# Optimization experiments

Hardware: AMD Instinct MI355X
Metric: run time of the kernel (lower is better)

The kernel has to match this reference:

```python
"""Hybrid bidirectional encoder layer (Griffin-style parallel gated branches).

Inputs:
  x   (BATCH, SEQ, D_MODEL) float32 residual stream
  mem (BATCH, N_MEM, D_MODEL) float32 fixed memory tokens
  per-layer parameters stacked over a leading DEPTH axis, plus final norm gain.
Output:
  (BATCH, SEQ, D_MODEL) float32

Per layer:
  h += W_out( sig(g_a) * Up_a(GQA(qk-rmsnorm, 2-D axial rotary)) + sig(g_p) * Up_p(MultiScalePool) )
  h += CrossAttn(rmsnorm(h), rmsnorm(mem))
  h += W2 relu(W1 rmsnorm(h))^2
then a final RMSNorm.
"""
import jax, jax.numpy as jnp
from jax import lax
import numpy as np

D_MODEL = 1024
BATCH = 16
SEQ = 2048
DEPTH = 1

N_MEM = 256
GRID_W = 64
HEAD_DIM = 64
N_Q_HEADS = D_MODEL // 128
N_KV_HEADS = N_Q_HEADS // 4
Q_PER_KV = N_Q_HEADS // N_KV_HEADS
ATTN_WIDTH = N_Q_HEADS * HEAD_DIM
KV_WIDTH = N_KV_HEADS * HEAD_DIM
POOL_WINDOWS = (2, 4, 8, 16)
N_POOL_GROUPS = len(POOL_WINDOWS)
POOL_WIDTH = D_MODEL // 2
POOL_GROUP = POOL_WIDTH // N_POOL_GROUPS
N_BRANCHES = 2
IN_WIDTH = ATTN_WIDTH + 2 * KV_WIDTH + POOL_WIDTH + N_BRANCHES * D_MODEL
Q_BLOCK = 128
ROPE_THETA = 10000.0
ROPE_AXIS_DIM = HEAD_DIM // 2
ROPE_FREQS = ROPE_AXIS_DIM // 2
N_X_HEADS = 4
X_HEAD_DIM = D_MODEL // N_X_HEADS
D_FF = 4 * D_MODEL
EPS = 1e-6


def rmsnorm(x, g):
    xf = x.astype(jnp.float32)
    y = xf * lax.rsqrt(jnp.mean(xf * xf, axis=-1, keepdims=True) + EPS)
    return (y * g.astype(jnp.float32)).astype(x.dtype)


def axial_rope_tables(seq_len):
    rows = seq_len // GRID_W
    row = jnp.repeat(jnp.arange(rows), GRID_W)
    col = jnp.tile(jnp.arange(GRID_W), rows)
    inv = ROPE_THETA ** (-jnp.arange(0, ROPE_AXIS_DIM, 2, dtype=jnp.float32) / ROPE_AXIS_DIM)
    ang = jnp.stack([row, col], axis=1).astype(jnp.float32)[:, :, None] * inv
    return jnp.cos(ang)[:, None, :, None, :], jnp.sin(ang)[:, None, :, None, :]


def apply_rope(x, cos, sin):
    b, s, h, _ = x.shape
    xr = x.reshape(b, s, h, 2, 2, ROPE_FREQS).astype(jnp.float32)
    rot = jnp.stack([-xr[..., 1, :], xr[..., 0, :]], axis=-2)
    return (xr * cos + rot * sin).reshape(x.shape).astype(x.dtype)


def gqa_block_attention(q, k, v):
    b, s, kvh, g, hd = q.shape
    nb = s // Q_BLOCK
    qb = q.reshape(b, nb, Q_BLOCK, kvh, g, hd).transpose(1, 0, 2, 3, 4, 5)
    scale = HEAD_DIM ** -0.5

    def one_block(q_blk):
        sc = jnp.einsum('bqkgd,bskd->bkgqs', q_blk, k).astype(jnp.float32) * scale
        p = jax.nn.softmax(sc, axis=-1).astype(v.dtype)
        return jnp.einsum('bkgqs,bskd->bqkgd', p, v)

    o = lax.map(one_block, qb)
    return o.transpose(1, 0, 2, 3, 4, 5).reshape(b, s, kvh * g * hd)


def multiscale_pool(u):
    b, s, ng, c = u.shape
    uf = u.astype(jnp.float32)
    csum = jnp.concatenate([jnp.zeros((b, 1, ng, c), jnp.float32), jnp.cumsum(uf, axis=1)], axis=1)
    t = jnp.arange(s)
    outs = []
    for gi, w in enumerate(POOL_WINDOWS):
        lo = jnp.clip(t - w // 2, 0, s)
        hi = jnp.clip(t + (w - w // 2), 0, s)
        win_sum = csum[:, hi, gi] - csum[:, lo, gi]
        cnt = (hi - lo).astype(jnp.float32)[None, :, None]
        outs.append(win_sum / cnt - uf[:, :, gi])
    return jnp.stack(outs, axis=2).astype(u.dtype)


def setup_inputs(seed: int = 0) -> dict:
    key = jax.random.key(seed)
    ks = jax.random.split(key, 24)
    f32 = jnp.float32

    def w(k, shape, fan_in):
        return jax.random.normal(k, shape, f32) * (fan_in ** -0.5)

    def gain(k, shape):
        return 1.0 + 0.02 * jax.random.normal(k, shape, f32)

    L = DEPTH
    return {
        "x": jax.random.normal(ks[0], (BATCH, SEQ, D_MODEL), f32),
        "mem": jax.random.normal(ks[1], (BATCH, N_MEM, D_MODEL), f32),
        "g_mix": gain(ks[2], (L, D_MODEL)),
        "w_in": w(ks[3], (L, D_MODEL, IN_WIDTH), D_MODEL),
        "b_gate": 0.01 * jax.random.normal(ks[4], (L, N_BRANCHES * D_MODEL), f32),
        "g_q": gain(ks[5], (L, HEAD_DIM)),
        "g_k": gain(ks[6], (L, HEAD_DIM)),
        "w_attn_up": w(ks[7], (L, ATTN_WIDTH, D_MODEL), ATTN_WIDTH),
        "pool_w": w(ks[8], (L, N_POOL_GROUPS, POOL_GROUP, POOL_GROUP), POOL_GROUP),
        "pool_scale": gain(ks[9], (L, POOL_WIDTH)),
        "w_pool_up": w(ks[10], (L, POOL_WIDTH, D_MODEL), POOL_WIDTH),
        "w_out": w(ks[11], (L, D_MODEL, D_MODEL), D_MODEL),
        "g_cross": gain(ks[12], (L, D_MODEL)),
        "g_mem": gain(ks[13], (L, D_MODEL)),
        "w_xq": w(ks[14], (L, D_MODEL, D_MODEL), D_MODEL),
        "w_xkv": w(ks[15], (L, D_MODEL, 2 * D_MODEL), D_MODEL),
        "w_xo": w(ks[16], (L, D_MODEL, D_MODEL), D_MODEL),
        "g_ffn": gain(ks[17], (L, D_MODEL)),
        "w_ff1": w(ks[18], (L, D_MODEL, D_FF), D_MODEL),
        "w_ff2": w(ks[19], (L, D_FF, D_MODEL), D_FF),
        "g_final": gain(ks[20], (D_MODEL,)),
    }


def reference(x, mem, g_mix, w_in, b_gate, g_q, g_k, w_attn_up, pool_w, pool_scale, w_pool_up,
              w_out, g_cross, g_mem, w_xq, w_xkv, w_xo, g_ffn, w_ff1, w_ff2, g_final):
    b, s, d = x.shape
    m_len = mem.shape[1]
    cos, sin = axial_rope_tables(s)
    h = x
    for l in range(DEPTH):
        n1 = rmsnorm(h, g_mix[l])
        proj = n1 @ w_in[l]
        q, k, v, u, gates = jnp.split(
            proj,
            np.cumsum([ATTN_WIDTH, KV_WIDTH, KV_WIDTH, POOL_WIDTH]).tolist(),
            axis=-1)
        q = rmsnorm(q.reshape(b, s, N_Q_HEADS, HEAD_DIM), g_q[l])
        k = rmsnorm(k.reshape(b, s, N_KV_HEADS, HEAD_DIM), g_k[l])
        q = apply_rope(q, cos, sin).reshape(b, s, N_KV_HEADS, Q_PER_KV, HEAD_DIM)
        k = apply_rope(k, cos, sin)
        v = v.reshape(b, s, N_KV_HEADS, HEAD_DIM)
        a = gqa_block_attention(q, k, v) @ w_attn_up[l]
        pooled = multiscale_pool(u.reshape(b, s, N_POOL_GROUPS, POOL_GROUP))
        pm = jnp.einsum('bsgc,gcd->bsgd', pooled, pool_w[l]).reshape(b, s, POOL_WIDTH)
        p = (pm * pool_scale[l]) @ w_pool_up[l]
        gt = jax.nn.sigmoid(gates + b_gate[l])
        g_a, g_p = jnp.split(gt, 2, axis=-1)
        h = h + (g_a * a + g_p * p) @ w_out[l]

        n2 = rmsnorm(h, g_cross[l])
        mn = rmsnorm(mem, g_mem[l])
        xq = (n2 @ w_xq[l]).reshape(b, s, N_X_HEADS, X_HEAD_DIM)
        xk, xv = jnp.split((mn @ w_xkv[l]).reshape(b, m_len, 2, N_X_HEADS, X_HEAD_DIM), 2, axis=2)
        xk, xv = xk[:, :, 0], xv[:, :, 0]
        sc = jnp.einsum('bshd,bmhd->bhsm', xq, xk).astype(jnp.float32) * (X_HEAD_DIM ** -0.5)
        pr = jax.nn.softmax(sc, axis=-1).astype(xv.dtype)
        xo = jnp.einsum('bhsm,bmhd->bshd', pr, xv).reshape(b, s, d)
        h = h + xo @ w_xo[l]

        n3 = rmsnorm(h, g_ffn[l])
        h = h + jnp.square(jax.nn.relu(n3 @ w_ff1[l])) @ w_ff2[l]
    return rmsnorm(h, g_final)
```

## Files before the change

### kernel.hip

```cpp
#include <hip/hip_runtime.h>
#include <hip/hip_cooperative_groups.h>
#include <hip/hip_bf16.h>
#include <cstdio>
#include <cstdint>
#include <cmath>
namespace cg = cooperative_groups;

#ifndef MK_PER_PHASE
#define MK_PER_PHASE 0
#endif

constexpr int DM = 1024, NB = 16, SEQ = 2048, TOK = NB * SEQ, NMEM = 256, MTOK = NB * NMEM;
constexpr int INW = 3328, DFF = 4096;
constexpr float EPS = 1e-6f;
constexpr float LOG2E = 1.4426950408889634f;
constexpr float QSCALE = 0.125f * LOG2E;
constexpr float XSCALE = 0.0625f * LOG2E;

namespace pg8 {
#define PG8_LAS __attribute__((address_space(3)))
typedef unsigned short bf16_t;
typedef short bf16x8 __attribute__((ext_vector_type(8)));
typedef float f32x4 __attribute__((ext_vector_type(4)));
typedef float f32x2 __attribute__((ext_vector_type(2)));
// ... 124 lines not shown
                for (int ai = 0; ai < 2; ++ai)
#pragma unroll
                    for (int m = 0; m < 4; ++m) { bf16_t* rowp = Gt + (size_t)(u.pm * BM + ai * HALF + wr * 64 + m * 16 + fr) * 2048 + gc0;
#pragma unroll
                        for (int bj = 0; bj < 2; ++bj)
#pragma unroll
                            for (int n = 0; n < 2; ++n) { f32x4 z = acc[ai][bj][m][n] + bv[bj][n]; f32x4 s;
#pragma unroll
                                for (int j = 0; j < 4; ++j) { const float zz = fminf(fmaxf(z[j], -30.f), 30.f); s[j] = __builtin_amdgcn_rcpf(1.0f + __builtin_amdgcn_exp2f(-zz * LOG2E)); }
                                u32x2 w; w.x = pk_bf16(s[0], s[1]); w.y = pk_bf16(s[2], s[3]); *(u32x2*)(rowp + bj * HALF + n * 16) = w; }
                        PG8_FENCE(); }
            }
        } else if (u.id == 1) {
            store_tile_bf16_np(acc, XK + (size_t)u.pm * BM * 1024 + u.pn * 256, 1024, wr, wc, fr, fq);
        } else {
            store_tile_bf16_np(acc, XVT + (size_t)u.pm * BM * 4096 + u.pn * 256, 4096, wr, wc, fr, fq);
        }
    }
};

struct EpiMix {
    static constexpr bool PERM = true, AFTER_DRAIN = false, HAS_MID = true;
    const bf16_t* Gt; bf16_t* MIX;
    __device__ __forceinline__ void mid(Acc& acc, const Unit& u, int wr, int wc, int fr, int fq) const { PG8_OPAQUE(fr);
#pragma unroll
        for (int ai = 0; ai < 2; ++ai)
#pragma unroll
            for (int m = 0; m < 4; ++m) { const bf16_t* grow = Gt + (size_t)(u.pm * BM + ai * HALF + wr * 64 + m * 16 + fr) * 2048 + u.pn * 256 + wc * 32 + 8 * fq;
#pragma unroll
                for (int bj = 0; bj < 2; ++bj) { const u32x4 ga = *(const u32x4*)(grow + bj * HALF), gp = *(const u32x4*)(grow + 1024 + bj * HALF);
                    f32x4 r0, r1;
                    r0[0] = bf_lo(ga.x) * __builtin_amdgcn_rcpf(bf_lo(gp.x)); r0[1] = bf_hi(ga.x) * __builtin_amdgcn_rcpf(bf_hi(gp.x));
                    r0[2] = bf_lo(ga.y) * __builtin_amdgcn_rcpf(bf_lo(gp.y)); r0[3] = bf_hi(ga.y) * __builtin_amdgcn_rcpf(bf_hi(gp.y));
                    r1[0] = bf_lo(ga.z) * __builtin_amdgcn_rcpf(bf_lo(gp.z)); r1[1] = bf_hi(ga.z) * __builtin_amdgcn_rcpf(bf_hi(gp.z));
                    r1[2] = bf_lo(ga.w) * __builtin_amdgcn_rcpf(bf_lo(gp.w)); r1[3] = bf_hi(ga.w) * __builtin_amdgcn_rcpf(bf_hi(gp.w));
                    acc[ai][bj][m][0] *= r0; acc[ai][bj][m][1] *= r1; }
                PG8_FENCE(); }
    }
    __device__ __forceinline__ void operator()(Acc& acc, const Unit& u, int wr, int wc, int fr, int fq, PG8_LAS float*, int) const { PG8_OPAQUE(fr);
#pragma unroll
        for (int ai = 0; ai < 2; ++ai)
#pragma unroll
            for (int m = 0; m < 4; ++m) { const size_t ro = (size_t)(u.pm * BM + ai * HALF + wr * 64 + m * 16 + fr); const int co = u.pn * 256 + wc * 32 + 8 * fq;
#pragma unroll
                for (int bj = 0; bj < 2; ++bj) { const u32x4 gp = *(const u32x4*)(Gt + ro * 2048 + 1024 + co + bj * HALF);
                    const f32x4 a = acc[ai][bj][m][0], b = acc[ai][bj][m][1]; u32x4 w;
                    w.x = pk_bf16(a[0] * bf_lo(gp.x), a[1] * bf_hi(gp.x)); w.y = pk_bf16(a[2] * bf_lo(gp.y), a[3] * bf_hi(gp.y));
                    w.z = pk_bf16(b[0] * bf_lo(gp.z), b[1] * bf_hi(gp.z)); w.w = pk_bf16(b[2] * bf_lo(gp.w), b[3] * bf_hi(gp.w));
                    *(u32x4*)(MIX + ro * 1024 + co + bj * HALF) = w; }
                PG8_FENCE(); }
    }
};

template <bool WRITE_HB> struct EpiRes {
    static constexpr bool PERM = false, AFTER_DRAIN = false, HAS_MID = false;
    const float* base; float* out; bf16_t* HB; float* SS;
    __device__ __forceinline__ void mid(Acc&, const Unit&, int, int, int, int) const {}
    __device__ __forceinline__ void operator()(Acc& acc, const Unit& u, int wr, int wc, int fr, int fq, PG8_LAS float*, int) const { PG8_OPAQUE(fr);
        const int col0 = u.pn * BM + wc * 32 + 4 * fq;
#pragma unroll
        for (int ai = 0; ai < 2; ++ai)
#pragma unroll
            for (int m = 0; m < 4; ++m) { const size_t row = (size_t)(u.pm * BM + ai * HALF + wr * 64 + m * 16 + fr); const size_t off = row * 1024 + col0; float ss = 0.f;
#pragma unroll
                for (int bj = 0; bj < 2; ++bj)
#pragma unroll
                    for (int n = 0; n < 2; ++n) { const f32x4 bs = *(const f32x4*)(base + off + bj * HALF + n * 16); const f32x4 h = bs + acc[ai][bj][m][n];
                        *(f32x4*)(out + off + bj * HALF + n * 16) = h; ss += (h[0] * h[0] + h[1] * h[1]) + (h[2] * h[2] + h[3] * h[3]);
                        if (WRITE_HB) { u32x2 w; w.x = pk_bf16(h[0], h[1]); w.y = pk_bf16(h[2], h[3]); *(u32x2*)(HB + off + bj * HALF + n * 16) = w; } }
                ss += __shfl_xor(ss, 16); ss += __shfl_xor(ss, 32);
                if (fq == 0) SS[row * 16 + u.pn * 4 + wc] = ss;
                PG8_FENCE(); }
    }
};

template <int ACT> struct EpiRowScale {
    static constexpr bool PERM = true, AFTER_DRAIN = false, HAS_MID = false;
    const float* SS; bf16_t* O; int ldc; float scale;
    __device__ __forceinline__ void mid(Acc&, const Unit&, int, int, int, int) const {}
    __device__ __forceinline__ void operator()(Acc& acc, const Unit& u, int wr, int wc, int fr, int fq, PG8_LAS float*, int) const { PG8_OPAQUE(fr);
#pragma unroll
        for (int ai = 0; ai < 2; ++ai)
#pragma unroll
            for (int m = 0; m < 4; ++m) { const size_t row = (size_t)(u.pm * BM + ai * HALF + wr * 64 + m * 16 + fr);
                const f32x4 p4 = *(const f32x4*)(SS + row * 16 + 4 * fq); float s = (p4[0] + p4[1]) + (p4[2] + p4[3]); s += __shfl_xor(s, 16); s += __shfl_xor(s, 32);
                const float rs = __builtin_amdgcn_rsqf(s * (1.0f / 1024.0f) + EPS) * scale;
                bf16_t* rowp = O + row * ldc + u.pn * 256 + wc * 32 + 8 * fq;
#pragma unroll
                for (int bj = 0; bj < 2; ++bj) { f32x4 a = acc[ai][bj][m][0] * rs, b = acc[ai][bj][m][1] * rs;
                    if (ACT == 1) {
#pragma unroll
                        for (int j = 0; j < 4; ++j) { const float x = fmaxf(a[j], 0.f), y = fmaxf(b[j], 0.f); a[j] = x * x; b[j] = y * y; } }
                    u32x4 w; w.x = pk_bf16(a[0], a[1]); w.y = pk_bf16(a[2], a[3]); w.z = pk_bf16(b[0], b[1]); w.w = pk_bf16(b[2], b[3]);
                    *(u32x4*)(rowp + bj * HALF) = w; }
                PG8_FENCE(); }
    }
};

struct EpiPlain {
    static constexpr bool PERM = true, AFTER_DRAIN = false, HAS_MID = false;
    bf16_t* O; int ldc;
    __device__ __forceinline__ void mid(Acc&, const Unit&, int, int, int, int) const {}
    __device__ __forceinline__ void operator()(Acc& acc, const Unit& u, int wr, int wc, int fr, int fq, PG8_LAS float*, int) const { PG8_OPAQUE(fr);
#pragma unroll
        for (int ai = 0; ai < 2; ++ai)
#pragma unroll
            for (int m = 0; m < 4; ++m) { bf16_t* rowp = O + (size_t)(u.pm * BM + ai * HALF + wr * 64 + m * 16 + fr) * ldc + u.pn * 256 + wc * 32 + 8 * fq;
#pragma unroll
                for (int bj = 0; bj < 2; ++bj) { const f32x4 a = acc[ai][bj][m][0], b = acc[ai][bj][m][1];
                    u32x4 w; w.x = pk_bf16(a[0], a[1]); w.y = pk_bf16(a[2], a[3]); w.z = pk_bf16(b[0], b[1]); w.w = pk_bf16(b[2], b[3]);
                    *(u32x4*)(rowp + bj * HALF) = w; } }
    }
};

struct EpiSoftmax {
    static constexpr bool PERM = true, AFTER_DRAIN = false, HAS_MID = false;
    bf16_t* P;
    __device__ __forceinline__ void mid(Acc&, const Unit&, int, int, int, int) const {}
    __device__ __forceinline__ void operator()(Acc& acc, const Unit& u, int wr, int wc, int fr, int fq, PG8_LAS float* xch, int) const { PG8_OPAQUE(fr);
        PG8_LAS float* xmax = xch; PG8_LAS float* xsum = xch + 1024;
#pragma unroll
        for (int ai = 0; ai < 2; ++ai)
// ... 357 lines not shown
    for(int r=0;r<16;++r){const int orow=crow(r,hi);
      #pragma unroll
      for(int d0=0;d0<2;++d0)stg[orow*64+d0*32+r32]=__float2bfloat16(o[d0][r]*rli[r]);}
    asm volatile("s_waitcnt lgkmcnt(0)":::"memory");
    #pragma unroll
    for(int i=0;i<4;++i){const int row=i*8+(lane>>3),ch=lane&7; const u32x4 v=*(const u32x4*)(stg+row*64+ch*8); ATTN_STORE16(Ow+(long)row*OP+ch*8,v);} }
  asm volatile("s_waitcnt lgkmcnt(0)\n\ts_barrier":::"memory");
  #undef DMA_K
  #undef DMA_V
  #undef CMASK
  #undef START
  #undef RESC
  #undef ROT
}
constexpr int ATTN_LDS_BYTES=LDS_BYTES;
template<int THRL=8> __device__ __forceinline__ void attn_phase(char*lds,const bf16*Q,const bf16*K,const bf16*V,bf16*O,int vcu,int G){
  for(int u=vcu;u<BATCH*NHEAD*(SEQ/QB);u+=G){ const int grp=u>>5, r=u&31; const int b=grp>>1, kvh=grp&1, hq=r>>3, qb=r&7; attn_unit<THRL>(b,kvh*4+hq,qb,Q,K,V,O,lds); }
}
#undef SBAR
#undef WAIT_BAR
}

constexpr size_t MiB = 1u << 20;
constexpr size_t WS_CTL = 0, CTL_ZERO_BYTES = 16384;
constexpr size_t WS_ROPE = 1 * MiB, WS_SS = 2 * MiB;
constexpr size_t WS_WIN = 4 * MiB, WS_WXKV = 11 * MiB, WS_WCAT = 15 * MiB, WS_WOUT = 17 * MiB, WS_WXQ = 19 * MiB, WS_WXO = 21 * MiB, WS_WFF1 = 23 * MiB, WS_WFF2 = 31 * MiB;
constexpr size_t WS_MN = 40 * MiB, WS_XK = 48 * MiB, WS_XVT = 56 * MiB, WS_HB = 64 * MiB;
constexpr size_t WS_R1 = 128 * MiB;
constexpr size_t WS_R2 = 192 * MiB;
constexpr size_t WS_R3 = 256 * MiB;
constexpr size_t WS_G = 320 * MiB;
constexpr size_t WS_F = 128 * MiB;
constexpr size_t WS_END = 448 * MiB;

constexpr int NWAVES = 8;
constexpr int RING_BYTES = 131072, XCH_OFF = RING_BYTES, MISC_OFF = XCH_OFF + 8192, LDS_BYTES = 147456;
#define GAS __attribute__((address_space(1)))
#define LAS __attribute__((address_space(3)))
typedef unsigned short bf16;
typedef unsigned v4u __attribute__((ext_vector_type(4)));
typedef float f32x4 __attribute__((ext_vector_type(4)));

__device__ __forceinline__ unsigned f2bf(float f) { unsigned u = __builtin_bit_cast(unsigned, f); return (u + 0x7fffu + ((u >> 16) & 1u)) >> 16; }
__device__ __forceinline__ unsigned pk2(float lo, float hi) { return f2bf(lo) | (f2bf(hi) << 16); }
__device__ __forceinline__ float wave_sum(float v) {
#pragma unroll
    for (int o = 1; o < 64; o <<= 1) v += __shfl_xor(v, o);
    return v;
}
#define LDS_WAIT() asm volatile("s_waitcnt lgkmcnt(0)" ::: "memory")

__device__ __forceinline__ void p0_transpose_item(const float* W, int ldw, bf16* WT, int ldt, LAS float* scr, int item, int nblk, int lane, const float* gk) {
    const int kb = item / nblk, nb = item % nblk, k0 = 64 * kb, n0 = 32 * nb;
#pragma unroll 8
    for (int i = 0; i < 32; ++i) { const int kk = 2 * i + (lane >> 5); float v = W[(size_t)(k0 + kk) * ldw + n0 + (lane & 31)]; if (gk) v *= gk[k0 + kk]; scr[kk * 33 + (lane & 31)] = v; }
    LDS_WAIT(); asm volatile("" ::: "memory");
    const int c = lane & 7;
#pragma unroll
    for (int j = 0; j < 4; ++j) { const int n = (lane >> 3) + 8 * j; const LAS float* s = scr + (8 * c) * 33 + n;
        v4u o; o.x = pk2(s[0 * 33], s[1 * 33]); o.y = pk2(s[2 * 33], s[3 * 33]); o.z = pk2(s[4 * 33], s[5 * 33]); o.w = pk2(s[6 * 33], s[7 * 33]);
        *(v4u*)(WT + (size_t)(n0 + n) * ldt + k0 + 8 * c) = o; }
    LDS_WAIT(); asm volatile("" ::: "memory");
}
__device__ __forceinline__ void rms_row_to_bf16(const float* xrow, const float* g, bf16* orow, int lane) {
    const f32x4* xr = (const f32x4*)xrow + lane; const f32x4* gr = (const f32x4*)g + lane;
    f32x4 v[4]; float s = 0.f;
#pragma unroll
    for (int j = 0; j < 4; ++j) { v[j] = xr[64 * j]; s += (v[j].x * v[j].x + v[j].y * v[j].y) + (v[j].z * v[j].z + v[j].w * v[j].w); }
    const float rs = 1.0f / sqrtf(wave_sum(s) * (1.f / 1024.f) + EPS);
    unsigned long long* o8 = (unsigned long long*)orow + lane;
#pragma unroll
    for (int j = 0; j < 4; ++j) { const f32x4 gg = gr[64 * j]; o8[64 * j] = (unsigned long long)pk2(v[j].x * rs * gg.x, v[j].y * rs * gg.y) | ((unsigned long long)pk2(v[j].z * rs * gg.z, v[j].w * rs * gg.w) << 32); }
}

typedef GAS unsigned gu32;
#define RLX_AGENT __ATOMIC_RELAXED, __HIP_MEMORY_SCOPE_AGENT
#define XB_TMO      128
#define XB_XCNT(j)  (256  + 64 * (j))
#define XB_XSUB(j)  (1280 + 64 * (j))
#define XB_XGEN(j)  (2304 + 64 * (j))
#define XB_TOP      3328
#define XB_TOPGEN   3392
#define XCD_BAR_WORDS 3456
#define XB_SPIN_CAP (1u << 18)

__device__ __forceinline__ unsigned xb_ld(unsigned* p)              { return __hip_atomic_load(p, __ATOMIC_RELAXED, __HIP_MEMORY_SCOPE_AGENT); }
__device__ __forceinline__ unsigned xb_add(unsigned* p, unsigned v) { return __hip_atomic_fetch_add(p, v, __ATOMIC_RELAXED, __HIP_MEMORY_SCOPE_AGENT); }
__device__ __forceinline__ unsigned xb_xcc_id() { return (unsigned)__builtin_amdgcn_s_getreg((3 << 11) | 20) & 0xFu; }
#define XB_SPIN(cond, bar) do { unsigned _sp = 0; while (cond) { __builtin_amdgcn_s_sleep(1); \
    if ((++_sp & 255u) == 0u) { if (xb_ld(&(bar)[XB_TMO])) break; if (_sp > XB_SPIN_CAP) { atomicAdd(&(bar)[XB_TMO], 1u); break; } } } } while (0)

struct XcdBarrier {
    unsigned* bar; unsigned x;
    volatile LAS unsigned* st;
};

__device__ __forceinline__ XcdBarrier xcd_barrier_post(unsigned* bar, volatile LAS unsigned* st) {
    XcdBarrier b; b.bar = bar; b.x = xb_xcc_id(); b.st = st;
    if (threadIdx.x == 0) (void)xb_add(&bar[XB_XCNT(b.x)], 1u);
    return b;
}
__device__ __forceinline__ void xcd_barrier_complete(unsigned* bar, unsigned x, unsigned& nloc, unsigned& nx) {
    const unsigned G = gridDim.x * gridDim.y * gridDim.z;
    unsigned sum, cnt, mine, sp = 0u;
    for (;;) {
        sum = 0u; cnt = 0u; mine = 0u;
#pragma unroll
        for (unsigned j = 0; j < 16; ++j) { const unsigned c = xb_ld(&bar[XB_XCNT(j)]); sum += c; cnt += (c > 0u) ? 1u : 0u; mine = (j == x) ? c : mine; }
        if (sum == G) break;
        __builtin_amdgcn_s_sleep(1);
        if ((++sp & 255u) == 0u) { if (xb_ld(&bar[XB_TMO])) break; if (sp > XB_SPIN_CAP) { atomicAdd(&bar[XB_TMO], 1u); break; } }
    }
    nloc = mine > 0u ? mine : 1u; nx = cnt > 0u ? cnt : 1u;
}

__device__ __forceinline__ void xcd_barrier(const XcdBarrier& b) {
    asm volatile("s_waitcnt vmcnt(0)" ::: "memory");
    __syncthreads();
    if (threadIdx.x == 0) {
        unsigned* bar = b.bar;
        __builtin_amdgcn_s_waitcnt(0);
        unsigned nloc = b.st[0], nx = b.st[1];
        if (nloc == 0u) { xcd_barrier_complete(bar, b.x, nloc, nx); b.st[0] = nloc; b.st[1] = nx; }
        const unsigned old = xb_add(&bar[XB_XSUB(b.x)], 1u);
        const unsigned gen = old / nloc;
// ... 18 lines not shown

struct Args {
    const float* in[21]; float* out; unsigned char* ws; int ph_lo, ph_hi;
};
enum { I_X = 0, I_MEM, I_GMIX, I_WIN, I_BGATE, I_GQ, I_GK, I_WATTN, I_POOLW, I_PSCALE, I_WPOOL, I_WOUT, I_GCROSS, I_GMEM, I_WXQ, I_WXKV, I_WXO, I_GFFN, I_WFF1, I_WFF2, I_GFINAL };
constexpr int N_PHASES = 12;

__global__ void __launch_bounds__(NWAVES * 64, 2) mega_fwd(Args args) {
    extern __shared__ __attribute__((aligned(16))) unsigned char lds[];
    LAS unsigned char* ldsp = (LAS unsigned char*)lds;
    LAS float* xch = (LAS float*)(ldsp + XCH_OFF);
    const int tid = threadIdx.x, lane = tid & 63, wave = __builtin_amdgcn_readfirstlane(tid >> 6);
    const int G = gridDim.x; const int bx = blockIdx.x;
    const int vcu = (G % 8 == 0) ? (bx % 8) * (G / 8) + bx / 8 : bx;
    unsigned char* ws = args.ws;
    const int lo = args.ph_lo, hi = args.ph_hi;
    bf16* Win_t = (bf16*)(ws + WS_WIN); bf16* Wxkv_t = (bf16*)(ws + WS_WXKV); bf16* Wcat_t = (bf16*)(ws + WS_WCAT); bf16* Wout_t = (bf16*)(ws + WS_WOUT);
    bf16* Wxq_t = (bf16*)(ws + WS_WXQ); bf16* Wxo_t = (bf16*)(ws + WS_WXO); bf16* Wff1_t = (bf16*)(ws + WS_WFF1); bf16* Wff2_t = (bf16*)(ws + WS_WFF2);
    float* ROPE = (float*)(ws + WS_ROPE); float* SS = (float*)(ws + WS_SS);
    bf16* MNb = (bf16*)(ws + WS_MN); bf16* XK = (bf16*)(ws + WS_XK); bf16* XVT = (bf16*)(ws + WS_XVT); bf16* HB = (bf16*)(ws + WS_HB);
    bf16* N1 = (bf16*)(ws + WS_R1); bf16* AP = (bf16*)(ws + WS_R1); bf16* Pm = (bf16*)(ws + WS_R1);
    bf16* Qb = (bf16*)(ws + WS_R2); bf16* Kb = (bf16*)(ws + WS_R2 + 32 * MiB); bf16* Vb = (bf16*)(ws + WS_R2 + 40 * MiB); bf16* MIX = (bf16*)(ws + WS_R2); bf16* XO = (bf16*)(ws + WS_R2);
    bf16* Ub = (bf16*)(ws + WS_R3); bf16* XQ = (bf16*)(ws + WS_R3);
    bf16* Gt = (bf16*)(ws + WS_G); bf16* Fb = (bf16*)(ws + WS_F);
    float* OUT = args.out;

    volatile LAS unsigned* MISC = (volatile LAS unsigned*)(ldsp + MISC_OFF);
    if (tid < 32) MISC[tid] = 0u;
    __syncthreads();
    XcdBarrier bar; bar.bar = (unsigned*)(ws + WS_CTL); bar.x = 0; bar.st = nullptr;
    if (!MK_PER_PHASE) bar = xcd_barrier_post((unsigned*)(ws + WS_CTL), MISC + 8);
    if (hi > 1000) cg::this_grid().sync();
#ifndef PHASE_MASK
#define PHASE_MASK 0xFFF
#endif
#define IN(k) (((PHASE_MASK >> (k)) & 1) && lo <= (k) && (k) < hi)
#ifndef REPEAT_MASK
#define REPEAT_MASK 0
#endif
#ifndef EXTRA_SYNCS
#define EXTRA_SYNCS 0
#endif
#define PHASE(k) if (IN(k)) for (int rep_ = 0; rep_ <= ((REPEAT_MASK >> (k)) & 1); ++rep_)
#define REP_SYNC() do { if (rep_) xcd_barrier(bar); } while (0)
#define SEAM(k) do { if (IN(k) && IN((k) + 1)) { xcd_barrier(bar); } } while (0)
    const int gw = vcu * NWAVES + wave, NGW = G * NWAVES;

    PHASE(0) { REP_SYNC();
        LAS float* scr = (LAS float*)(ldsp + wave * 16384);
        constexpr int I0 = 16 * 104, I1 = 16 * 64, I2 = 8 * 32, I3 = 16 * 32, I4 = 16 * 32, I5 = 16 * 32, I6 = 16 * 128, I7 = 64 * 32, IFOLD = 1024;
        constexpr int NITEMS = I0 + I1 + I2 + I3 + I4 + I5 + I6 + I7 + IFOLD;
        for (int it = gw; it < NITEMS; it += NGW) {
            int r = it;
            if (r < I0) { p0_transpose_item(args.in[I_WIN], INW, Win_t, 1024, scr, r, 104, lane, nullptr); continue; } r -= I0;
            if (r < I1) { p0_transpose_item(args.in[I_WXKV], 2048, Wxkv_t, 1024, scr, r, 64, lane, nullptr); continue; } r -= I1;
            if (r < I2) { p0_transpose_item(args.in[I_WATTN], 1024, Wcat_t, 1024, scr, r, 32, lane, nullptr); continue; } r -= I2;
            if (r < I3) { p0_transpose_item(args.in[I_WOUT], 1024, Wout_t, 1024, scr, r, 32, lane, nullptr); continue; } r -= I3;
            if (r < I4) { p0_transpose_item(args.in[I_WXQ], 1024, Wxq_t, 1024, scr, r, 32, lane, args.in[I_GCROSS]); continue; } r -= I4;
            if (r < I5) { p0_transpose_item(args.in[I_WXO], 1024, Wxo_t, 1024, scr, r, 32, lane, nullptr); continue; } r -= I5;
            if (r < I6) { p0_transpose_item(args.in[I_WFF1], 4096, Wff1_t, 1024, scr, r, 128, lane, args.in[I_GFFN]); continue; } r -= I6;
            if (r < I7) { p0_transpose_item(args.in[I_WFF2], 1024, Wff2_t, 4096, scr, r, 32, lane, nullptr); continue; } r -= I7;
            {
                const int g = r >> 8, cb = (r >> 4) & 15, nb = r & 15, n = nb * 64 + lane, c0 = cb * 8;
                const float* pw = args.in[I_POOLW] + (size_t)g * 128 * 128 + (size_t)c0 * 128; const float* ps = args.in[I_PSCALE] + g * 128; const float* wp = args.in[I_WPOOL] + (size_t)g * 128 * 1024 + n;
                float a[8];
#pragma unroll
                for (int cc = 0; cc < 8; ++cc) a[cc] = 0.f;
                for (int d = 0; d < 128; ++d) { const float w = wp[(size_t)d * 1024] * ps[d];
#pragma unroll
                    for (int cc = 0; cc < 8; ++cc) a[cc] += pw[cc * 128 + d] * w; }
                v4u o; o.x = pk2(a[0], a[1]); o.y = pk2(a[2], a[3]); o.z = pk2(a[4], a[5]); o.w = pk2(a[6], a[7]);
                *(v4u*)(Wcat_t + (size_t)n * 1024 + 512 + g * 128 + c0) = o;
            }
        }
        {
            const int gt = vcu * NWAVES * 64 + tid;
            if (gt < 1024) { const int pos = gt >> 4, f = gt & 15; const float inv = exp2f(-(float)f * (13.287712379549449f / 16.0f));
                const float ang = (float)pos * inv; float rev = ang * 0.15915494309189535f; rev -= floorf(rev);
                ROPE[gt] = __builtin_amdgcn_cosf(rev); ROPE[1024 + gt] = __builtin_amdgcn_sinf(rev); }
        }
        for (int m = gw; m < TOK + MTOK; m += NGW) {
            if (m < TOK) rms_row_to_bf16(args.in[I_X] + (size_t)m * DM, args.in[I_GMIX], N1 + (size_t)m * DM, lane);
            else rms_row_to_bf16(args.in[I_MEM] + (size_t)(m - TOK) * DM, args.in[I_GMEM], MNb + (size_t)(m - TOK) * DM, lane);
        }
    }
    SEAM(0);

    PHASE(1) { REP_SYNC();
        typedef pg8::ProbP1<(long)WS_R1, (long)WS_WIN, (long)WS_MN, (long)WS_WXKV> P1; P1 S; S.ws = (const char*)ws; S.G = G; S.c = bx; S.K = 1024; S.lda = 1024; S.ldb = 1024; S.mid = -1;
        pg8::EpiP1 E{Qb, Kb, Vb, Ub, Gt, XK, XVT, args.in[I_BGATE], args.in[I_GQ], args.in[I_GK], ROPE};
        pg8::gemm_phase<pg8::EpiP1, P1, true, true>(ldsp, xch, S, E);
    }
    SEAM(1);

    PHASE(2) { REP_SYNC();
        attn_body::attn_phase((char*)lds, (const attn_body::bf16*)Qb, (const attn_body::bf16*)Kb, (const attn_body::bf16*)Vb, (attn_body::bf16*)AP, vcu, G);
        const int grp = lane >> 4, hw = 1 << grp;
        for (int t = gw; t < TOK; t += NGW) {
            const int s = t & (SEQ - 1); const int lo_s = max(s - hw, 0), hi_s = min(s + hw, SEQ);
            const bf16* ub = Ub + (size_t)(t - s) * 512 + lane * 8;
            float a[8];
#pragma unroll
            for (int j = 0; j < 8; ++j) a[j] = 0.f;
            for (int ss = lo_s; ss < hi_s; ++ss) { const v4u w = *(const v4u*)(ub + (size_t)ss * 512);
                a[0] += pg8::bf_lo(w.x); a[1] += pg8::bf_hi(w.x); a[2] += pg8::bf_lo(w.y); a[3] += pg8::bf_hi(w.y); a[4] += pg8::bf_lo(w.z); a[5] += pg8::bf_hi(w.z); a[6] += pg8::bf_lo(w.w); a[7] += pg8::bf_hi(w.w); }
            const v4u w = *(const v4u*)(ub + (size_t)s * 512); const float ic = 1.0f / (float)(hi_s - lo_s);
            v4u o; o.x = pk2(a[0] * ic - pg8::bf_lo(w.x), a[1] * ic - pg8::bf_hi(w.x)); o.y = pk2(a[2] * ic - pg8::bf_lo(w.y), a[3] * ic - pg8::bf_hi(w.y));
            o.z = pk2(a[4] * ic - pg8::bf_lo(w.z), a[5] * ic - pg8::bf_hi(w.z)); o.w = pk2(a[6] * ic - pg8::bf_lo(w.w), a[7] * ic - pg8::bf_hi(w.w));
            *(v4u*)(AP + (size_t)t * 1024 + 512 + lane * 8) = o;
        }
    }
    SEAM(2);

    PHASE(3) { REP_SYNC();
        pg8::ProbMN S = pg8::make_plain(AP, Wcat_t, TOK, 1024, 1024, G, bx); S.mid = 8;
        pg8::EpiMix E{Gt, MIX};
        pg8::gemm_phase<pg8::EpiMix, pg8::ProbMN, true, true>(ldsp, xch, S, E);
    }
    SEAM(3);

    PHASE(4) { REP_SYNC();
        pg8::ProbMN S = pg8::make_plain(MIX, Wout_t, TOK, 1024, 1024, G, bx);
        pg8::EpiRes<true> E{args.in[I_X], OUT, HB, SS};
        pg8::gemm_phase<pg8::EpiRes<true>, pg8::ProbMN, true, true>(ldsp, xch, S, E);
    }
    SEAM(4);

    PHASE(5) { REP_SYNC();
        pg8::ProbMN S = pg8::make_plain(HB, Wxq_t, TOK, 1024, 1024, G, bx);
        pg8::EpiRowScale<0> E{SS, XQ, 1024, XSCALE};
        pg8::gemm_phase<pg8::EpiRowScale<0>, pg8::ProbMN, true, true>(ldsp, xch, S, E);
    }
    SEAM(5);

    PHASE(6) { REP_SYNC();
        pg8::ProbMN S; S.A = XQ; S.B = XK; S.nM = TOK / 256; S.nN = 4; S.G = G; S.c = bx; S.K = 256; S.lda = 1024; S.ldb = 1024; S.mid = -1;
        S.a_pm = 256L * 1024; S.a_pn = 256; S.b_pb = 256L * 1024; S.b_pn = 256;
        pg8::EpiSoftmax E{Pm};
        pg8::gemm_phase<pg8::EpiSoftmax, pg8::ProbMN, true, true>(ldsp, xch, S, E);
    }
    SEAM(6);

    PHASE(7) { REP_SYNC();
        pg8::ProbMN S; S.A = Pm; S.B = XVT; S.nM = TOK / 256; S.nN = 4; S.G = G; S.c = bx; S.K = 256; S.lda = 1024; S.ldb = 4096; S.mid = -1;
        S.a_pm = 256L * 1024; S.a_pn = 256; S.b_pb = 256; S.b_pn = 256L * 4096;
        pg8::EpiPlain E{XO, 1024};
        pg8::gemm_phase<pg8::EpiPlain, pg8::ProbMN, true, true>(ldsp, xch, S, E);
    }
    SEAM(7);

    PHASE(8) { REP_SYNC();
        pg8::ProbMN S = pg8::make_plain(XO, Wxo_t, TOK, 1024, 1024, G, bx);
        pg8::EpiRes<true> E{OUT, OUT, HB, SS};
        pg8::gemm_phase<pg8::EpiRes<true>, pg8::ProbMN, true, true>(ldsp, xch, S, E);
    }
    SEAM(8);

    PHASE(9) { REP_SYNC();
        pg8::ProbMN S = pg8::make_plain(HB, Wff1_t, TOK, 4096, 1024, G, bx);
        pg8::EpiRowScale<1> E{SS, Fb, 4096, 1.0f};
        pg8::gemm_phase<pg8::EpiRowScale<1>, pg8::ProbMN, true, true>(ldsp, xch, S, E);
    }
    SEAM(9);

    PHASE(10) { REP_SYNC();
        pg8::ProbMN S = pg8::make_plain(Fb, Wff2_t, TOK, 1024, 4096, G, bx);
        pg8::EpiRes<false> E{OUT, OUT, HB, SS};
        pg8::gemm_phase<pg8::EpiRes<false>, pg8::ProbMN, true, true>(ldsp, xch, S, E);
    }
    SEAM(10);

    PHASE(11) { REP_SYNC();
        const f32x4* gr = (const f32x4*)args.in[I_GFINAL] + lane;
        for (int m = gw; m < TOK; m += NGW) {
            f32x4* xr = (f32x4*)(OUT + (size_t)m * DM) + lane;
            float s = (lane < 16) ? SS[(size_t)m * 16 + lane] : 0.f; s = wave_sum(s);
            const float rs = 1.0f / sqrtf(s * (1.f / 1024.f) + EPS);
#pragma unroll
            for (int j = 0; j < 4; ++j) { f32x4 v = xr[64 * j]; const f32x4 gg = gr[64 * j]; v = v * rs * gg; xr[64 * j] = v; }
        }
    }
    for (int e_ = 0; e_ < EXTRA_SYNCS; ++e_) xcd_barrier(bar);
#undef IN
#undef SEAM
}

extern "C" void kernel_launch(void* const* d_in, const int* in_sizes, int n_in, void* d_out, int out_size, void* d_ws, size_t ws_size, hipStream_t stream) {
    static int grid = 0;
    if (grid == 0) {
        if (n_in != 21 || in_sizes[0] != TOK * DM || out_size != TOK * DM || ws_size < WS_END) {
            fprintf(stderr, "kernel_launch: unexpected shapes: n_in %d in0 %d out %d ws %zu (need >= %zu)\n", n_in, n_in > 0 ? in_sizes[0] : -1, out_size, ws_size, (size_t)WS_END); grid = -1; return; }
        int dev = 0, cus = 0, per_cu = 0;
        if (hipGetDevice(&dev) != hipSuccess || hipDeviceGetAttribute(&cus, hipDeviceAttributeMultiprocessorCount, dev) != hipSuccess) { grid = -1; return; }
        if (hipFuncSetAttribute((const void*)mega_fwd, hipFuncAttributeMaxDynamicSharedMemorySize, LDS_BYTES) != hipSuccess) { fprintf(stderr, "kernel_launch: hipFuncSetAttribute failed\n"); grid = -1; return; }
        if (hipOccupancyMaxActiveBlocksPerMultiprocessor(&per_cu, (const void*)mega_fwd, NWAVES * 64, LDS_BYTES) != hipSuccess || per_cu < 1) { fprintf(stderr, "kernel_launch: occupancy query says %d\n", per_cu); per_cu = 1; }
        (void)hipGetLastError();
        grid = cus * per_cu;
    }
    if (grid < 0) return;
    if (hipMemsetAsync((char*)d_ws + WS_CTL, 0, CTL_ZERO_BYTES, stream) != hipSuccess) { fprintf(stderr, "kernel_launch: memset failed\n"); return; }
    Args a{};
    for (int i = 0; i < 21; ++i) a.in[i] = (const float*)d_in[i];
    a.out = (float*)d_out; a.ws = (unsigned char*)d_ws;
#if MK_PER_PHASE
    for (int p = 0; p < N_PHASES; ++p) { a.ph_lo = p; a.ph_hi = p + 1; hipLaunchKernelGGL(mega_fwd, dim3(grid), dim3(NWAVES * 64), LDS_BYTES, stream, a); }
#else
    a.ph_lo = 0; a.ph_hi = N_PHASES;
    void* kargs[] = {&a};
    hipError_t e = hipLaunchCooperativeKernel((const void*)mega_fwd, dim3(grid), dim3(NWAVES * 64), kargs, LDS_BYTES, stream);
    if (e != hipSuccess) fprintf(stderr, "kernel_launch: cooperative launch failed: %s (grid %d)\n", hipGetErrorString(e), grid);
#endif
}
```

Baseline: 1.664 ms.

## Keep residual stream in bf16, slide pooling windows, batch rmsnorm rows, reorder fold work

```diff
diff --git a/kernel.hip b/kernel.hip
--- a/kernel.hip
+++ b/kernel.hip
@@ -200,22 +200,24 @@
     }
 };
 
-template <bool WRITE_HB> struct EpiRes {
-    static constexpr bool PERM = false, AFTER_DRAIN = false, HAS_MID = false;
-    const float* base; float* out; bf16_t* HB; float* SS;
+template <int MODE> struct EpiRes {
+    static constexpr bool PERM = true, AFTER_DRAIN = false, HAS_MID = false;
+    const float* basef; bf16_t* HB; float* SS;
     __device__ __forceinline__ void mid(Acc&, const Unit&, int, int, int, int) const {}
-    __device__ __forceinline__ void operator()(Acc& acc, const Unit& u, int wr, int wc, int fr, int fq, PG8_LAS float*, int) const { PG8_OPAQUE(fr);
-        const int col0 = u.pn * BM + wc * 32 + 4 * fq;
+    __device__ __forceinline__ void operator()(Acc& acc, const Unit& u, int wr, int wc, int fr, int fq, PG8_LAS float*, int) const {
+        const int col0 = u.pn * BM + wc * 32 + 8 * fq;
 #pragma unroll
         for (int ai = 0; ai < 2; ++ai)
 #pragma unroll
             for (int m = 0; m < 4; ++m) { const size_t row = (size_t)(u.pm * BM + ai * HALF + wr * 64 + m * 16 + fr); const size_t off = row * 1024 + col0; float ss = 0.f;
 #pragma unroll
-                for (int bj = 0; bj < 2; ++bj)
-#pragma unroll
-                    for (int n = 0; n < 2; ++n) { const f32x4 bs = *(const f32x4*)(base + off + bj * HALF + n * 16); const f32x4 h = bs + acc[ai][bj][m][n];
-                        *(f32x4*)(out + off + bj * HALF + n * 16) = h; ss += (h[0] * h[0] + h[1] * h[1]) + (h[2] * h[2] + h[3] * h[3]);
-                        if (WRITE_HB) { u32x2 w; w.x = pk_bf16(h[0], h[1]); w.y = pk_bf16(h[2], h[3]); *(u32x2*)(HB + off + bj * HALF + n * 16) = w; } }
+                for (int bj = 0; bj < 2; ++bj) { f32x4 b0, b1;
+                    if (MODE == 0) { b0 = *(const f32x4*)(basef + off + bj * HALF); b1 = *(const f32x4*)(basef + off + bj * HALF + 4); }
+                    else { const u32x4 w = *(const u32x4*)(HB + off + bj * HALF); b0 = (f32x4){bf_lo(w.x), bf_hi(w.x), bf_lo(w.y), bf_hi(w.y)}; b1 = (f32x4){bf_lo(w.z), bf_hi(w.z), bf_lo(w.w), bf_hi(w.w)}; }
+                    const f32x4 h0 = b0 + acc[ai][bj][m][0], h1 = b1 + acc[ai][bj][m][1];
+                    ss += (h0[0] * h0[0] + h0[1] * h0[1]) + (h0[2] * h0[2] + h0[3] * h0[3]) + (h1[0] * h1[0] + h1[1] * h1[1]) + (h1[2] * h1[2] + h1[3] * h1[3]);
+                    u32x4 o; o.x = pk_bf16(h0[0], h0[1]); o.y = pk_bf16(h0[2], h0[3]); o.z = pk_bf16(h1[0], h1[1]); o.w = pk_bf16(h1[2], h1[3]);
+                    *(u32x4*)(HB + off + bj * HALF) = o; }
                 ss += __shfl_xor(ss, 16); ss += __shfl_xor(ss, 32);
                 if (fq == 0) SS[row * 16 + u.pn * 4 + wc] = ss;
                 PG8_FENCE(); }
@@ -679,7 +681,7 @@
 
 __device__ __forceinline__ void p0_transpose_item(const float* W, int ldw, bf16* WT, int ldt, LAS float* scr, int item, int nblk, int lane, const float* gk) {
     const int kb = item / nblk, nb = item % nblk, k0 = 64 * kb, n0 = 32 * nb;
-#pragma unroll 8
+#pragma unroll 16
     for (int i = 0; i < 32; ++i) { const int kk = 2 * i + (lane >> 5); float v = W[(size_t)(k0 + kk) * ldw + n0 + (lane & 31)]; if (gk) v *= gk[k0 + kk]; scr[kk * 33 + (lane & 31)] = v; }
     LDS_WAIT(); asm volatile("" ::: "memory");
     const int c = lane & 7;
@@ -689,15 +691,22 @@
         *(v4u*)(WT + (size_t)(n0 + n) * ldt + k0 + 8 * c) = o; }
     LDS_WAIT(); asm volatile("" ::: "memory");
 }
-__device__ __forceinline__ void rms_row_to_bf16(const float* xrow, const float* g, bf16* orow, int lane) {
-    const f32x4* xr = (const f32x4*)xrow + lane; const f32x4* gr = (const f32x4*)g + lane;
-    f32x4 v[4]; float s = 0.f;
-#pragma unroll
-    for (int j = 0; j < 4; ++j) { v[j] = xr[64 * j]; s += (v[j].x * v[j].x + v[j].y * v[j].y) + (v[j].z * v[j].z + v[j].w * v[j].w); }
-    const float rs = 1.0f / sqrtf(wave_sum(s) * (1.f / 1024.f) + EPS);
-    unsigned long long* o8 = (unsigned long long*)orow + lane;
-#pragma unroll
-    for (int j = 0; j < 4; ++j) { const f32x4 gg = gr[64 * j]; o8[64 * j] = (unsigned long long)pk2(v[j].x * rs * gg.x, v[j].y * rs * gg.y) | ((unsigned long long)pk2(v[j].z * rs * gg.z, v[j].w * rs * gg.w) << 32); }
+template <int R> __device__ __forceinline__ void rms_rows_to_bf16(const float* xrow, const float* g, bf16* orow, int lane) {
+    const f32x4* gr = (const f32x4*)g + lane;
+    f32x4 v[R][4]; float s[R];
+#pragma unroll
+    for (int r = 0; r < R; ++r) { const f32x4* xr = (const f32x4*)(xrow + (size_t)r * 1024) + lane;
+#pragma unroll
+        for (int j = 0; j < 4; ++j) v[r][j] = xr[64 * j]; }
+#pragma unroll
+    for (int r = 0; r < R; ++r) { s[r] = 0.f;
+#pragma unroll
+        for (int j = 0; j < 4; ++j) s[r] += (v[r][j].x * v[r][j].x + v[r][j].y * v[r][j].y) + (v[r][j].z * v[r][j].z + v[r][j].w * v[r][j].w); }
+#pragma unroll
+    for (int r = 0; r < R; ++r) { const float rs = 1.0f / sqrtf(wave_sum(s[r]) * (1.f / 1024.f) + EPS);
+        unsigned long long* o8 = (unsigned long long*)(orow + (size_t)r * 1024) + lane;
+#pragma unroll
+        for (int j = 0; j < 4; ++j) { const f32x4 gg = gr[64 * j]; o8[64 * j] = (unsigned long long)pk2(v[r][j].x * rs * gg.x, v[r][j].y * rs * gg.y) | ((unsigned long long)pk2(v[r][j].z * rs * gg.z, v[r][j].w * rs * gg.w) << 32); } }
 }
 
 typedef GAS unsigned gu32;
@@ -822,6 +831,22 @@
         constexpr int NITEMS = I0 + I1 + I2 + I3 + I4 + I5 + I6 + I7 + IFOLD;
         for (int it = gw; it < NITEMS; it += NGW) {
             int r = it;
+            if (r < IFOLD) {
+                const int g = r >> 8, cb = (r >> 4) & 15, nb = r & 15, n = nb * 64 + lane, c0 = cb * 8;
+                const float* pw = args.in[I_POOLW] + (size_t)g * 128 * 128 + (size_t)c0 * 128; const float* ps = args.in[I_PSCALE] + g * 128; const float* wp = args.in[I_WPOOL] + (size_t)g * 128 * 1024 + n;
+                float a[8];
+#pragma unroll
+                for (int cc = 0; cc < 8; ++cc) a[cc] = 0.f;
+                for (int d0 = 0; d0 < 128; d0 += 16) { float w[16];
+#pragma unroll
+                    for (int dd = 0; dd < 16; ++dd) w[dd] = wp[(size_t)(d0 + dd) * 1024];
+#pragma unroll
+                    for (int dd = 0; dd < 16; ++dd) { const float ws_ = w[dd] * ps[d0 + dd];
+#pragma unroll
+                        for (int cc = 0; cc < 8; ++cc) a[cc] += pw[cc * 128 + d0 + dd] * ws_; } }
+                v4u o; o.x = pk2(a[0], a[1]); o.y = pk2(a[2], a[3]); o.z = pk2(a[4], a[5]); o.w = pk2(a[6], a[7]);
+                *(v4u*)(Wcat_t + (size_t)n * 1024 + 512 + g * 128 + c0) = o;
+                continue; } r -= IFOLD;
             if (r < I0) { p0_transpose_item(args.in[I_WIN], INW, Win_t, 1024, scr, r, 104, lane, nullptr); continue; } r -= I0;
             if (r < I1) { p0_transpose_item(args.in[I_WXKV], 2048, Wxkv_t, 1024, scr, r, 64, lane, nullptr); continue; } r -= I1;
             if (r < I2) { p0_transpose_item(args.in[I_WATTN], 1024, Wcat_t, 1024, scr, r, 32, lane, nullptr); continue; } r -= I2;
@@ -829,19 +854,7 @@
             if (r < I4) { p0_transpose_item(args.in[I_WXQ], 1024, Wxq_t, 1024, scr, r, 32, lane, args.in[I_GCROSS]); continue; } r -= I4;
             if (r < I5) { p0_transpose_item(args.in[I_WXO], 1024, Wxo_t, 1024, scr, r, 32, lane, nullptr); continue; } r -= I5;
             if (r < I6) { p0_transpose_item(args.in[I_WFF1], 4096, Wff1_t, 1024, scr, r, 128, lane, args.in[I_GFFN]); continue; } r -= I6;
-            if (r < I7) { p0_transpose_item(args.in[I_WFF2], 1024, Wff2_t, 4096, scr, r, 32, lane, nullptr); continue; } r -= I7;
-            {
-                const int g = r >> 8, cb = (r >> 4) & 15, nb = r & 15, n = nb * 64 + lane, c0 = cb * 8;
-                const float* pw = args.in[I_POOLW] + (size_t)g * 128 * 128 + (size_t)c0 * 128; const float* ps = args.in[I_PSCALE] + g * 128; const float* wp = args.in[I_WPOOL] + (size_t)g * 128 * 1024 + n;
-                float a[8];
-#pragma unroll
-                for (int cc = 0; cc < 8; ++cc) a[cc] = 0.f;
-                for (int d = 0; d < 128; ++d) { const float w = wp[(size_t)d * 1024] * ps[d];
-#pragma unroll
-                    for (int cc = 0; cc < 8; ++cc) a[cc] += pw[cc * 128 + d] * w; }
-                v4u o; o.x = pk2(a[0], a[1]); o.y = pk2(a[2], a[3]); o.z = pk2(a[4], a[5]); o.w = pk2(a[6], a[7]);
-                *(v4u*)(Wcat_t + (size_t)n * 1024 + 512 + g * 128 + c0) = o;
-            }
+            p0_transpose_item(args.in[I_WFF2], 1024, Wff2_t, 4096, scr, r, 32, lane, nullptr);
         }
         {
             const int gt = vcu * NWAVES * 64 + tid;
@@ -849,9 +862,9 @@
                 const float ang = (float)pos * inv; float rev = ang * 0.15915494309189535f; rev -= floorf(rev);
                 ROPE[gt] = __builtin_amdgcn_cosf(rev); ROPE[1024 + gt] = __builtin_amdgcn_sinf(rev); }
         }
-        for (int m = gw; m < TOK + MTOK; m += NGW) {
-            if (m < TOK) rms_row_to_bf16(args.in[I_X] + (size_t)m * DM, args.in[I_GMIX], N1 + (size_t)m * DM, lane);
-            else rms_row_to_bf16(args.in[I_MEM] + (size_t)(m - TOK) * DM, args.in[I_GMEM], MNb + (size_t)(m - TOK) * DM, lane);
+        for (int m4 = gw; m4 < (TOK + MTOK) / 4; m4 += NGW) { const int m = m4 * 4;
+            if (m < TOK) rms_rows_to_bf16<4>(args.in[I_X] + (size_t)m * DM, args.in[I_GMIX], N1 + (size_t)m * DM, lane);
+            else rms_rows_to_bf16<4>(args.in[I_MEM] + (size_t)(m - TOK) * DM, args.in[I_GMEM], MNb + (size_t)(m - TOK) * DM, lane);
         }
     }
     SEAM(0);
@@ -866,18 +879,27 @@
     PHASE(2) { REP_SYNC();
         attn_body::attn_phase((char*)lds, (const attn_body::bf16*)Qb, (const attn_body::bf16*)Kb, (const attn_body::bf16*)Vb, (attn_body::bf16*)AP, vcu, G);
         const int grp = lane >> 4, hw = 1 << grp;
-        for (int t = gw; t < TOK; t += NGW) {
-            const int s = t & (SEQ - 1); const int lo_s = max(s - hw, 0), hi_s = min(s + hw, SEQ);
-            const bf16* ub = Ub + (size_t)(t - s) * 512 + lane * 8;
+        for (int ch = gw; ch < TOK / 16; ch += NGW) {
+            const int t0 = ch * 16, s0 = t0 & (SEQ - 1);
+            const bf16* ub = Ub + (size_t)(t0 - s0) * 512 + lane * 8;
             float a[8];
 #pragma unroll
             for (int j = 0; j < 8; ++j) a[j] = 0.f;
-            for (int ss = lo_s; ss < hi_s; ++ss) { const v4u w = *(const v4u*)(ub + (size_t)ss * 512);
-                a[0] += pg8::bf_lo(w.x); a[1] += pg8::bf_hi(w.x); a[2] += pg8::bf_lo(w.y); a[3] += pg8::bf_hi(w.y); a[4] += pg8::bf_lo(w.z); a[5] += pg8::bf_hi(w.z); a[6] += pg8::bf_lo(w.w); a[7] += pg8::bf_hi(w.w); }
-            const v4u w = *(const v4u*)(ub + (size_t)s * 512); const float ic = 1.0f / (float)(hi_s - lo_s);
-            v4u o; o.x = pk2(a[0] * ic - pg8::bf_lo(w.x), a[1] * ic - pg8::bf_hi(w.x)); o.y = pk2(a[2] * ic - pg8::bf_lo(w.y), a[3] * ic - pg8::bf_hi(w.y));
-            o.z = pk2(a[4] * ic - pg8::bf_lo(w.z), a[5] * ic - pg8::bf_hi(w.z)); o.w = pk2(a[6] * ic - pg8::bf_lo(w.w), a[7] * ic - pg8::bf_hi(w.w));
-            *(v4u*)(AP + (size_t)t * 1024 + 512 + lane * 8) = o;
+#pragma unroll
+            for (int k = 0; k < 16; ++k) { const int r = s0 - hw + k;
+                if (k < 2 * hw && r >= 0 && r < SEQ) { const v4u w = *(const v4u*)(ub + (size_t)r * 512);
+                    a[0] += pg8::bf_lo(w.x); a[1] += pg8::bf_hi(w.x); a[2] += pg8::bf_lo(w.y); a[3] += pg8::bf_hi(w.y); a[4] += pg8::bf_lo(w.z); a[5] += pg8::bf_hi(w.z); a[6] += pg8::bf_lo(w.w); a[7] += pg8::bf_hi(w.w); } }
+#pragma unroll 4
+            for (int i = 0; i < 16; ++i) { const int s = s0 + i; const int lo_s = max(s - hw, 0), hi_s = min(s + hw, SEQ);
+                const v4u w = *(const v4u*)(ub + (size_t)s * 512); const float ic = 1.0f / (float)(hi_s - lo_s);
+                v4u o; o.x = pk2(a[0] * ic - pg8::bf_lo(w.x), a[1] * ic - pg8::bf_hi(w.x)); o.y = pk2(a[2] * ic - pg8::bf_lo(w.y), a[3] * ic - pg8::bf_hi(w.y));
+                o.z = pk2(a[4] * ic - pg8::bf_lo(w.z), a[5] * ic - pg8::bf_hi(w.z)); o.w = pk2(a[6] * ic - pg8::bf_lo(w.w), a[7] * ic - pg8::bf_hi(w.w));
+                *(v4u*)(AP + (size_t)(t0 + i) * 1024 + 512 + lane * 8) = o;
+                if (s + hw < SEQ) { const v4u p = *(const v4u*)(ub + (size_t)(s + hw) * 512);
+                    a[0] += pg8::bf_lo(p.x); a[1] += pg8::bf_hi(p.x); a[2] += pg8::bf_lo(p.y); a[3] += pg8::bf_hi(p.y); a[4] += pg8::bf_lo(p.z); a[5] += pg8::bf_hi(p.z); a[6] += pg8::bf_lo(p.w); a[7] += pg8::bf_hi(p.w); }
+                if (s - hw >= 0) { const v4u q = *(const v4u*)(ub + (size_t)(s - hw) * 512);
+                    a[0] -= pg8::bf_lo(q.x); a[1] -= pg8::bf_hi(q.x); a[2] -= pg8::bf_lo(q.y); a[3] -= pg8::bf_hi(q.y); a[4] -= pg8::bf_lo(q.z); a[5] -= pg8::bf_hi(q.z); a[6] -= pg8::bf_lo(q.w); a[7] -= pg8::bf_hi(q.w); }
+            }
         }
     }
     SEAM(2);
@@ -891,8 +913,8 @@
 
     PHASE(4) { REP_SYNC();
         pg8::ProbMN S = pg8::make_plain(MIX, Wout_t, TOK, 1024, 1024, G, bx);
-        pg8::EpiRes<true> E{args.in[I_X], OUT, HB, SS};
-        pg8::gemm_phase<pg8::EpiRes<true>, pg8::ProbMN, true, true>(ldsp, xch, S, E);
+        pg8::EpiRes<0> E{args.in[I_X], HB, SS};
+        pg8::gemm_phase<pg8::EpiRes<0>, pg8::ProbMN, true, true>(ldsp, xch, S, E);
     }
     SEAM(4);
 
@@ -921,8 +943,8 @@
 
     PHASE(8) { REP_SYNC();
         pg8::ProbMN S = pg8::make_plain(XO, Wxo_t, TOK, 1024, 1024, G, bx);
-        pg8::EpiRes<true> E{OUT, OUT, HB, SS};
-        pg8::gemm_phase<pg8::EpiRes<true>, pg8::ProbMN, true, true>(ldsp, xch, S, E);
+        pg8::EpiRes<1> E{nullptr, HB, SS};
+        pg8::gemm_phase<pg8::EpiRes<1>, pg8::ProbMN, true, true>(ldsp, xch, S, E);
     }
     SEAM(8);
 
@@ -935,19 +957,25 @@
 
     PHASE(10) { REP_SYNC();
         pg8::ProbMN S = pg8::make_plain(Fb, Wff2_t, TOK, 1024, 4096, G, bx);
-        pg8::EpiRes<false> E{OUT, OUT, HB, SS};
-        pg8::gemm_phase<pg8::EpiRes<false>, pg8::ProbMN, true, true>(ldsp, xch, S, E);
+        pg8::EpiRes<1> E{nullptr, HB, SS};
+        pg8::gemm_phase<pg8::EpiRes<1>, pg8::ProbMN, true, true>(ldsp, xch, S, E);
     }
     SEAM(10);
 
     PHASE(11) { REP_SYNC();
-        const f32x4* gr = (const f32x4*)args.in[I_GFINAL] + lane;
-        for (int m = gw; m < TOK; m += NGW) {
-            f32x4* xr = (f32x4*)(OUT + (size_t)m * DM) + lane;
-            float s = (lane < 16) ? SS[(size_t)m * 16 + lane] : 0.f; s = wave_sum(s);
-            const float rs = 1.0f / sqrtf(s * (1.f / 1024.f) + EPS);
-#pragma unroll
-            for (int j = 0; j < 4; ++j) { f32x4 v = xr[64 * j]; const f32x4 gg = gr[64 * j]; v = v * rs * gg; xr[64 * j] = v; }
+        const f32x4* gf = (const f32x4*)args.in[I_GFINAL];
+        const f32x4 g0 = gf[2 * lane], g1 = gf[2 * lane + 1], g2 = gf[128 + 2 * lane], g3 = gf[128 + 2 * lane + 1];
+        for (int m4 = gw; m4 < TOK / 4; m4 += NGW) { const int m = m4 * 4;
+            v4u w0[4], w1[4]; float sp[4];
+#pragma unroll
+            for (int r = 0; r < 4; ++r) { const bf16* hr = HB + (size_t)(m + r) * DM + lane * 8; w0[r] = *(const v4u*)hr; w1[r] = *(const v4u*)(hr + 512); sp[r] = (lane < 16) ? SS[(size_t)(m + r) * 16 + lane] : 0.f; }
+#pragma unroll
+            for (int r = 0; r < 4; ++r) { const float rs = 1.0f / sqrtf(wave_sum(sp[r]) * (1.f / 1024.f) + EPS);
+                f32x4* orow = (f32x4*)(OUT + (size_t)(m + r) * DM) + 2 * lane;
+                orow[0] = (f32x4){pg8::bf_lo(w0[r].x), pg8::bf_hi(w0[r].x), pg8::bf_lo(w0[r].y), pg8::bf_hi(w0[r].y)} * rs * g0;
+                orow[1] = (f32x4){pg8::bf_lo(w0[r].z), pg8::bf_hi(w0[r].z), pg8::bf_lo(w0[r].w), pg8::bf_hi(w0[r].w)} * rs * g1;
+                orow[128] = (f32x4){pg8::bf_lo(w1[r].x), pg8::bf_hi(w1[r].x), pg8::bf_lo(w1[r].y), pg8::bf_hi(w1[r].y)} * rs * g2;
+                orow[129] = (f32x4){pg8::bf_lo(w1[r].z), pg8::bf_hi(w1[r].z), pg8::bf_lo(w1[r].w), pg8::bf_hi(w1[r].w)} * rs * g3; }
         }
     }
     for (int e_ = 0; e_ < EXTRA_SYNCS; ++e_) xcd_barrier(bar);
```

Measured after the change: 1.487 ms. 10.6% less time.
